# Kernel tuning notes

Hardware: AMD Instinct MI355X
Metric: run time of the kernel (lower is better)

## Reference

```python
"""Hybrid streaming encoder step, YOCO-style dual path.

Layers 0..N_A-1: RMSNorm -> multi-scale retention (RetNet, chunkwise-recurrent, per-token causal) -> residual,
                 RMSNorm -> SwiGLU -> residual.
After layer N_A-1 the residual stream is RMSNorm-ed once and projected to ONE shared K/V (grouped, 4 kv heads)
and per-head log-forget values log f = log_sigmoid(w_f.x + b_f).
Layers N_A..DEPTH-1: RMSNorm -> query proj -> forgetting attention (FoX) over the shared K/V with logit bias
                 F[t]-F[s] (F = cumsum log f), per-token causal, 128-query blocks -> residual; RMSNorm -> SwiGLU -> residual.
Final RMSNorm.

Inputs:
  x_prompt   (BATCH, SEQ, D_MODEL)        first SEQ frames of BATCH new streams (positions 0..SEQ-1)
  x_sample   (DEC_BATCH, DEC_SEQ, D_MODEL) next frames of running streams (positions PAST_LEN..)
  state_ret  (N_A, DEC_BATCH, RET_HEADS, RET_DK, RET_DV)   retention state per A layer
  cache_k    (DEC_BATCH, PAST_LEN, FOX_KV_HEADS, FOX_HD)   shared keys
  cache_v    (DEC_BATCH, PAST_LEN, FOX_KV_HEADS, FOX_HD)   shared values
  cache_logf (DEC_BATCH, PAST_LEN, FOX_HEADS)              shared per-row log-forget values
  then weights.
Output tuple:
  (y_prompt (BATCH,SEQ,D), y_sample (DEC_BATCH,DEC_SEQ,D),
   ret_state_prompt (N_A,BATCH,H,DK,DV), k_prompt (BATCH,SEQ,KVH,HD), v_prompt (BATCH,SEQ,KVH,HD),
   logf_prompt (BATCH,SEQ,FOX_HEADS),
   ret_state_sample (N_A,DEC_BATCH,H,DK,DV), k_sample (DEC_BATCH,DEC_SEQ,KVH,HD), v_sample (DEC_BATCH,DEC_SEQ,KVH,HD),
   logf_sample (DEC_BATCH,DEC_SEQ,FOX_HEADS))
"""
import jax, jax.numpy as jnp
from jax import lax

D_MODEL = 2048
BATCH = 4
SEQ = 8192
DEPTH = 2
DEC_BATCH = 8
DEC_SEQ = 32
PAST_LEN = 1024

CHUNK = 64
N_A = DEPTH // 2
N_B = DEPTH - N_A
RET_HEADS = 8
RET_DK = D_MODEL // RET_HEADS
RET_DV = 2 * D_MODEL // RET_HEADS
RET_QK = RET_HEADS * RET_DK
RET_V = RET_HEADS * RET_DV
ROPE_BASE = 10000.0
FOX_HEADS = 16
FOX_HD = D_MODEL // FOX_HEADS
FOX_KV_HEADS = 4
FOX_GROUP = FOX_HEADS // FOX_KV_HEADS
Q_BLOCK = 128
D_FF = -(-8 * D_MODEL // (3 * 256)) * 256
NORM_EPS = 1e-6
GN_EPS = 1e-5


F32 = jnp.float32


def _rmsnorm(x, g):
    x32 = x.astype(F32)
    y = x32 * lax.rsqrt(jnp.mean(x32 * x32, axis=-1, keepdims=True) + NORM_EPS)
    return (y * g.astype(F32)).astype(x.dtype)


def _swiglu(xn, wg, wu, wd):
    return (jax.nn.silu(xn @ wg) * (xn @ wu)) @ wd


def _rope(x, pos):
    half = x.shape[-1] // 2
    inv = ROPE_BASE ** (-jnp.arange(half, dtype=F32) / half)
    ang = pos.astype(F32)[:, None] * inv[None, :]
    cos = jnp.cos(ang)[None, :, None, :]
    sin = jnp.sin(ang)[None, :, None, :]
    x1, x2 = x[..., :half], x[..., half:]
    return jnp.concatenate([x1 * cos - x2 * sin, x1 * sin + x2 * cos], axis=-1)


def _log_gamma():
    return jnp.log(1.0 - jnp.exp2(-5.0 - jnp.arange(RET_HEADS, dtype=F32)))


def _ret_chunk(S, q, k, v, lg):
    c = q.shape[1]
    idx = jnp.arange(c, dtype=F32)
    diff = idx[:, None] - idx[None, :]
    dmask = jnp.where(diff >= 0, jnp.exp(lg[:, None, None] * jnp.maximum(diff, 0.0)), 0.0)
    scores = jnp.einsum('blhd,bmhd->bhlm', q, k) * dmask[None]
    inner = jnp.einsum('bhlm,bmhe->blhe', scores, v)
    cross = jnp.einsum('blhd,bhde->blhe', q, S) * jnp.exp(lg[None, :] * (idx[:, None] + 1.0))[None, :, :, None]
    kw = jnp.exp(lg[None, :] * (c - 1.0 - idx)[:, None])
    S_new = jnp.exp(lg * c)[None, :, None, None] * S + jnp.einsum('blhd,blhe->bhde', k * kw[None, :, :, None], v)
    return S_new, inner + cross


def _retention(xn, S0, pos, w_in, w_o):
    B, L, _ = xn.shape
    proj = xn @ w_in
    q, k, v, g = jnp.split(proj, [RET_QK, 2 * RET_QK, 2 * RET_QK + RET_V], axis=-1)
    q = _rope(q.reshape(B, L, RET_HEADS, RET_DK).astype(F32), pos)
    k = _rope(k.reshape(B, L, RET_HEADS, RET_DK).astype(F32), pos) * (RET_DK ** -0.5)
    v = v.reshape(B, L, RET_HEADS, RET_DV).astype(F32)
    c = min(CHUNK, L)
    n = L // c
    def to_chunks(t):
        return t.reshape(B, n, c, *t.shape[2:]).swapaxes(0, 1)
    lg = _log_gamma()
    S_fin, o = lax.scan(lambda S, xs: _ret_chunk(S, xs[0], xs[1], xs[2], lg), S0.astype(F32),
                        (to_chunks(q), to_chunks(k), to_chunks(v)))
    o = o.swapaxes(0, 1).reshape(B, L, RET_HEADS, RET_DV)
    mu = jnp.mean(o, axis=-1, keepdims=True)
    var = jnp.mean(jnp.square(o - mu), axis=-1, keepdims=True)
    o = (o - mu) * lax.rsqrt(var + GN_EPS)
    o = o.reshape(B, L, RET_V) * jax.nn.silu(g.astype(F32))
    return o.astype(xn.dtype) @ w_o, S_fin


def _shared_kv(h, norm_kv, w_k, w_v, w_f, b_f):
    B, L, _ = h.shape
    hn = _rmsnorm(h, norm_kv)
    k = (hn @ w_k).reshape(B, L, FOX_KV_HEADS, FOX_HD)
    v = (hn @ w_v).reshape(B, L, FOX_KV_HEADS, FOX_HD)
    logf = jax.nn.log_sigmoid((hn @ w_f).astype(F32) + b_f.astype(F32))
    return k, v, logf


def _fox_block(q, fq, qpos, k, v, fk, kpos):
    s = jnp.einsum('bqkgd,bskd->bkgqs', q, k).astype(F32) * (FOX_HD ** -0.5)
    s = s + jnp.transpose(fq, (0, 2, 3, 1))[..., None] - jnp.transpose(fk, (0, 2, 3, 1))[..., None, :]
    mask = kpos[None, :] <= qpos[:, None]
    p = jax.nn.softmax(jnp.where(mask, s, -jnp.inf), axis=-1)
    return jnp.einsum('bkgqs,bskd->bqkgd', p.astype(v.dtype), v)


def _fox(xn, k, v, F, q_start, w_q, w_o):
    B, Lq, _ = xn.shape
    Lk = k.shape[1]
    q = (xn @ w_q).reshape(B, Lq, FOX_KV_HEADS, FOX_GROUP, FOX_HD)
    Fk = F.reshape(B, Lk, FOX_KV_HEADS, FOX_GROUP)
    Fq = Fk[:, q_start:]
    kpos = jnp.arange(Lk)
    qpos = q_start + jnp.arange(Lq)
    qblk = min(Q_BLOCK, Lq)
    nb = Lq // qblk
    def blocks(t):
        return t.reshape(B, nb, qblk, *t.shape[2:]).swapaxes(0, 1)
    o = lax.map(lambda a: _fox_block(a[0], a[1], a[2], k, v, Fk, kpos),
                (blocks(q), blocks(Fq), qpos.reshape(nb, qblk)))
    o = o.swapaxes(0, 1).reshape(B, Lq, FOX_HEADS * FOX_HD)
    return o @ w_o


def setup_inputs(seed: int = 0) -> dict:
    key = jax.random.key(seed)
    ks = jax.random.split(key, 24)
    def w(k, shape, fan_in):
        return jax.random.normal(k, shape, F32) * (fan_in ** -0.5)
    def gain(k, shape):
        return 1.0 + 0.02 * jax.random.normal(k, shape, F32)
    return {
        'x_prompt': jax.random.normal(ks[0], (BATCH, SEQ, D_MODEL), F32),
        'x_sample': jax.random.normal(ks[1], (DEC_BATCH, DEC_SEQ, D_MODEL), F32),
        'state_ret': 0.5 * jax.random.normal(ks[2], (N_A, DEC_BATCH, RET_HEADS, RET_DK, RET_DV), F32),
        'cache_k': jax.random.normal(ks[3], (DEC_BATCH, PAST_LEN, FOX_KV_HEADS, FOX_HD), F32),
        'cache_v': jax.random.normal(ks[4], (DEC_BATCH, PAST_LEN, FOX_KV_HEADS, FOX_HD), F32),
        'cache_logf': jax.nn.log_sigmoid(4.0 + jax.random.normal(ks[5], (DEC_BATCH, PAST_LEN, FOX_HEADS), F32)),
        'norm_mix': gain(ks[6], (DEPTH, D_MODEL)),
        'norm_ffn': gain(ks[7], (DEPTH, D_MODEL)),
        'norm_kv': gain(ks[8], (D_MODEL,)),
        'norm_final': gain(ks[9], (D_MODEL,)),
        'w_ret_in': w(ks[10], (N_A, D_MODEL, 2 * RET_QK + 2 * RET_V), D_MODEL),
        'w_ret_o': w(ks[11], (N_A, RET_V, D_MODEL), RET_V),
        'w_kv_k': w(ks[12], (D_MODEL, FOX_KV_HEADS * FOX_HD), D_MODEL),
        'w_kv_v': w(ks[13], (D_MODEL, FOX_KV_HEADS * FOX_HD), D_MODEL),
        'w_kv_f': w(ks[14], (D_MODEL, FOX_HEADS), D_MODEL),
        'b_kv_f': jnp.linspace(1.0, 6.0, FOX_HEADS, dtype=F32) + 0.1 * jax.random.normal(ks[15], (FOX_HEADS,), F32),
        'w_fox_q': w(ks[16], (N_B, D_MODEL, FOX_HEADS * FOX_HD), D_MODEL),
        'w_fox_o': w(ks[17], (N_B, FOX_HEADS * FOX_HD, D_MODEL), FOX_HEADS * FOX_HD),
        'w_ffn_gate': w(ks[18], (DEPTH, D_MODEL, D_FF), D_MODEL),
        'w_ffn_up': w(ks[19], (DEPTH, D_MODEL, D_FF), D_MODEL),
        'w_ffn_down': w(ks[20], (DEPTH, D_FF, D_MODEL), D_FF),
    }


def reference(x_prompt, x_sample, state_ret, cache_k, cache_v, cache_logf, norm_mix, norm_ffn, norm_kv,
              norm_final, w_ret_in, w_ret_o, w_kv_k, w_kv_v, w_kv_f, b_kv_f, w_fox_q, w_fox_o,
              w_ffn_gate, w_ffn_up, w_ffn_down):
    Bp, Lp, _ = x_prompt.shape
    Ls = x_sample.shape[1]
    past = cache_k.shape[1]
    pos_p = jnp.arange(Lp)
    pos_s = past + jnp.arange(Ls)
    hp, hs = x_prompt, x_sample
    S_p_list, S_s_list = [], []
    for layer in range(DEPTH):
        if layer < N_A:
            S0p = jnp.zeros((Bp, RET_HEADS, RET_DK, RET_DV), F32)
            yp, Sp = _retention(_rmsnorm(hp, norm_mix[layer]), S0p, pos_p, w_ret_in[layer], w_ret_o[layer])
            ys, Ss = _retention(_rmsnorm(hs, norm_mix[layer]), state_ret[layer], pos_s, w_ret_in[layer], w_ret_o[layer])
            S_p_list.append(Sp)
            S_s_list.append(Ss)
        else:
            if layer == N_A:
                k_p, v_p, lf_p = _shared_kv(hp, norm_kv, w_kv_k, w_kv_v, w_kv_f, b_kv_f)
                k_s, v_s, lf_s = _shared_kv(hs, norm_kv, w_kv_k, w_kv_v, w_kv_f, b_kv_f)
                F_p = jnp.cumsum(lf_p, axis=1)
                k_all = jnp.concatenate([cache_k.astype(k_s.dtype), k_s], axis=1)
                v_all = jnp.concatenate([cache_v.astype(v_s.dtype), v_s], axis=1)
                F_s = jnp.cumsum(jnp.concatenate([cache_logf.astype(F32), lf_s], axis=1), axis=1)
            j = layer - N_A
            yp = _fox(_rmsnorm(hp, norm_mix[layer]), k_p, v_p, F_p, 0, w_fox_q[j], w_fox_o[j])
            ys = _fox(_rmsnorm(hs, norm_mix[layer]), k_all, v_all, F_s, past, w_fox_q[j], w_fox_o[j])
        hp = hp + yp
        hs = hs + ys
        hp = hp + _swiglu(_rmsnorm(hp, norm_ffn[layer]), w_ffn_gate[layer], w_ffn_up[layer], w_ffn_down[layer])
        hs = hs + _swiglu(_rmsnorm(hs, norm_ffn[layer]), w_ffn_gate[layer], w_ffn_up[layer], w_ffn_down[layer])
    y_prompt = _rmsnorm(hp, norm_final)
    y_sample = _rmsnorm(hs, norm_final)
    ret_state_prompt = jnp.stack(S_p_list, axis=0)
    ret_state_sample = jnp.stack(S_s_list, axis=0)
    return (y_prompt, y_sample, ret_state_prompt, k_p, v_p, lf_p, ret_state_sample, k_s, v_s, lf_s)
```

## Files before the change

### kernel.hip

```cpp
#include <hip/hip_runtime.h>
#include <hip/hip_cooperative_groups.h>
#include <cstdio>
#include <cstdint>
namespace cg = cooperative_groups;
__device__ __forceinline__ int opaque_tid() { int t = threadIdx.x; asm volatile("" : "+v"(t)); return t; }
namespace pg8 {
#define PG8_LAS __attribute__((address_space(3)))
typedef unsigned short bf16_t;
typedef short bf16x8 __attribute__((ext_vector_type(8)));
typedef float f32x4 __attribute__((ext_vector_type(4)));
typedef unsigned u32x4 __attribute__((ext_vector_type(4)));
constexpr int BM = 256, BK = 64, HALF = 128, HTB = HALF * BK * 2  , STAGE_BYTES = 8 * HTB, NXCD = 8, WGM = 8;

__host__ __device__ __forceinline__ int lds_byte(int r, int c) { const int st = (r >> 4) * 2 + (c >> 5), rr = r & 15, cc = c & 31, ob = rr * 64 + cc * 2; return st * 1024 + (ob ^ (((ob >> 9) & 1) << 5)); }
__host__ __device__ __forceinline__ void stage_rc(int b, int& R, int& C) { const int st = b / 1024, sb = b % 1024, swz = sb ^ (((sb >> 9) & 1) << 5); R = (st >> 1) * 16 + swz / 64; C = (st & 1) * 32 + (swz % 64) / 2; }
__host__ __device__ __forceinline__ int perm32(int rho) { const int n = rho >> 4, i = rho & 15; return 8 * (i >> 2) + 4 * n + (i & 3); }

struct Unit { int pm, pn; };
struct Gemm { const bf16_t* A; const bf16_t* Bt; int M, N, K, lda; };

struct StaticOrder {
    int nM, nN, nwg, G, c;
    __host__ __device__ void init(int M, int N, int G_, int c_) { nM = M / BM; nN = N / BM; nwg = nM * nN; G = G_; c = c_; }
    __host__ __device__ bool next(int i, Unit& u) const {
        const long L = (long)i * G + c; if (L >= nwg) return false;
        int wgid = (int)L; { const int q = nwg / NXCD, r = nwg % NXCD, xcd = wgid % NXCD, off = wgid / NXCD; wgid = (xcd < r ? xcd * (q + 1) : r * (q + 1) + (xcd - r) * q) + off; }
        const int nig = WGM * nN, gid = wgid / nig, fm = gid * WGM, gsz = (nM - fm) < WGM ? (nM - fm) : WGM;
        u.pm = fm + ((wgid % nig) % gsz); u.pn = (wgid % nig) / gsz; return true;
    }
    __device__ __forceinline__ void a_ready(const Unit&) const {}
    __device__ __forceinline__ void done(const Unit&) const {}
};

__device__ __forceinline__ unsigned cvt_pk_bf16(float lo, float hi) { unsigned r; asm volatile("v_cvt_pk_bf16_f32 %0, %1, %2" : "=v"(r) : "v"(lo), "v"(hi)); return r; }
template <class Epi, class Sched, bool ALIGN_EPI = false, bool SP2 = false>
__device__ __forceinline__ void gemm_phase(PG8_LAS unsigned char* lds, const Gemm g, const Sched& S, const Epi& E) {
    const int tid = opaque_tid(), wid = __builtin_amdgcn_readfirstlane(tid >> 6), lane = tid & 63, wr = wid >> 2, wc = wid & 3, fr = lane & 15, fq = lane >> 4;
    const int K = g.K, nt = K / BK;
    unsigned voffA[2], voffB[2];
#pragma unroll
    for (int i = 0; i < 2; ++i) { int R, C; stage_rc(tid * 16 + i * 8192, R, C); const int Rb = Epi::PERM ? ((R & ~31) + perm32(R & 31)) : R;
        voffA[i] = (unsigned)(R * g.lda + C) * 2u; voffB[i] = (unsigned)(Rb * K + C) * 2u; }
    const size_t kstep = (size_t)(BK * 2);
    const size_t hstep = (size_t)HALF * K * 2, hstepA = (size_t)HALF * g.lda * 2;
    const size_t tstep = 2 * hstep, tstepA = 2 * hstepA;
// ... 536 lines not shown
        const bool more_pass = pass == 0 && it.qb1 != it.qb0, more_item = L + stride < total, last = !more_pass && !more_item;
        SwaItem itn = it; int passn = pass + 1, Ln = L;
        if (!more_pass) { passn = 0; Ln = more_item ? L + stride : L; itn = swa_decode(Ln, nb, nh, nhkv, nqb, nx, nramp, order); }
        const BlockRef<bf16, bf16> nxt = last ? cur : mk_ref(itn, passn, Q, K, V, O, FB);
        causal_swa_block<bf16, bf16>(cur, nxt, 8192, W, lds, S);
        if (last) break;
        cur = nxt; it = itn; pass = passn; L = Ln;
    }
}
}
constexpr size_t WS_WIN = 0, WS_WRO = 50331648, WS_WGU0 = 67108864, WS_WGU1 = 113246208, WS_WDN0 = 159383552, WS_WDN1 = 182452224,
                 WS_WO = 205520896, WS_WKVF = 213909504  , WS_COS = 227540992, WS_SIN = 231735296, WS_FB = 235929600, WS_FS = WS_FB + 2097152, WS_SSQ = WS_FS + 540672  , WS_BAR = WS_SSQ + 396288  ,
                 WS_BIG = 239075328;
constexpr size_t SZ_ROWS2K = (size_t)TALL * DM * 2;
constexpr size_t BIG_XN = 0, BIG_ACT = SZ_ROWS2K, BIG_HKV = BIG_ACT + (size_t)TALL * DFF * 2, BIG_KB = BIG_HKV + SZ_ROWS2K, BIG_VB = BIG_KB + (size_t)TP * 512 * 2,
                 BIG_KALL = BIG_VB + (size_t)TP * 512 * 2, BIG_VALL = BIG_KALL + (size_t)8 * LKS * 512 * 2, BIG_END = BIG_VALL + (size_t)8 * LKS * 512 * 2;
static_assert(BIG_END <= (size_t)TALL * NPROJ * 2, "layer-1 buffers fit in the PROJ region");
constexpr size_t WS_END = WS_BIG + (size_t)TALL * NPROJ * 2;
static_assert(WS_END <= (size_t)1073741824, "workspace fits 1 GiB");
constexpr size_t OUT_Y = 0, OUT_SP = 67633152, OUT_KP = 71827456, OUT_VP = 88604672, OUT_LFP = 105381888, OUT_SS = 105906176, OUT_KS = 114294784, OUT_VS = 114425856, OUT_LFS = 114556928;
constexpr int NWAVES = 8, LDS_BYTES = 149504;

struct Params { const float* in[21]; float* out; unsigned char* ws; };

__device__ __forceinline__ float wave_sum(float v) {
#pragma unroll
    for (int o = 1; o < 64; o <<= 1) v += __shfl_xor(v, o);
    return v;
}
__device__ __forceinline__ float bf2f(unsigned short b) { return __uint_as_float(((unsigned)b) << 16); }
__device__ __forceinline__ unsigned pk2(float lo, float hi) { return pg8::cvt_pk_bf16(lo, hi); }

__device__ __forceinline__ void transpose_item(const float* W, int K, int N, bf16_t* WT, int k0, int n0, int drow0, LAS float* scr, int lane, const float* gain = nullptr) {
#pragma unroll 8
    for (int i = 0; i < 32; ++i) { const int kk = 2 * i + (lane >> 5); scr[kk * 33 + (lane & 31)] = W[(size_t)(k0 + kk) * N + n0 + (lane & 31)] * (gain ? gain[k0 + kk] : 1.f); }
    asm volatile("s_waitcnt lgkmcnt(0)" ::: "memory");
    const int c = lane & 7;
#pragma unroll
    for (int j = 0; j < 4; ++j) { const int n = (lane >> 3) + 8 * j; const LAS float* s = scr + (8 * c) * 33 + n;
        u32x4 o; o.x = pk2(s[0 * 33], s[1 * 33]); o.y = pk2(s[2 * 33], s[3 * 33]); o.z = pk2(s[4 * 33], s[5 * 33]); o.w = pk2(s[6 * 33], s[7 * 33]);
        *(u32x4*)(WT + (size_t)(drow0 + n) * K + k0 + 8 * c) = o; }
    asm volatile("s_waitcnt lgkmcnt(0)" ::: "memory");
}
__device__ __forceinline__ void tr_plain(const float* W, int K, int N, bf16_t* WT, int row_off, LAS float* scr, int item, int lane, const float* gain = nullptr) {
    const int nblk = N / 32, kb = item / nblk, nb = item % nblk; transpose_item(W, K, N, WT, 64 * kb, 32 * nb, row_off + 32 * nb, scr, lane, gain);
}
__device__ __forceinline__ void tr_gu(const float* W, bf16_t* WT, int up, LAS float* scr, int item, int lane, const float* gain) {
    const int nblk = DFF / 32, kb = item / nblk, nb = item % nblk, n0 = 32 * nb; transpose_item(W, DM, DFF, WT, 64 * kb, n0, (n0 >> 7) * 256 + up * 128 + (n0 & 127), scr, lane, gain);
}
template <int MODE  >
__device__ __forceinline__ void rms_row(const float* xrow, const float* g1, bf16_t* o1, const float* g2, bf16_t* o2, float* of, int lane) {
    const f32x4* xr = (const f32x4*)xrow + lane;
    f32x4 v[8]; float s = 0.f;
#pragma unroll
    for (int j = 0; j < 8; ++j) { v[j] = xr[64 * j]; s += (v[j].x * v[j].x + v[j].y * v[j].y) + (v[j].z * v[j].z + v[j].w * v[j].w); }
    const float rs = 1.0f / sqrtf(wave_sum(s) * (1.f / DM) + 1e-6f);
#pragma unroll
    for (int j = 0; j < 8; ++j) { const f32x4 ga = ((const f32x4*)g1)[64 * j + lane]; const f32x4 y = v[j] * rs;
        if (MODE == 2) { ((f32x4*)of)[64 * j + lane] = y * ga; }
        else { u32x2 w; w.x = pk2(y.x * ga.x, y.y * ga.y); w.y = pk2(y.z * ga.z, y.w * ga.w); ((u32x2*)o1)[64 * j + lane] = w;
            if (MODE == 1) { const f32x4 gb = ((const f32x4*)g2)[64 * j + lane]; u32x2 w2; w2.x = pk2(y.x * gb.x, y.y * gb.y); w2.y = pk2(y.z * gb.z, y.w * gb.w); ((u32x2*)o2)[64 * j + lane] = w2; } } }
}

namespace ret {
constexpr int QOFF = 0, KOFF = 33792, STOFF = 67584, VOFF = 101376, POFF = 110592, RS = 528, VS = 144;
typedef short v4i16_t __attribute__((ext_vector_type(4)));
__device__ __forceinline__ bf16x8 frag_rm(const LAS char* base, int stride, int i0, int k0, int fr, int fq) { return *(const LAS bf16x8*)(base + (i0 + fr) * stride + (k0 + 8 * fq) * 2); }
__device__ __forceinline__ s16x4 tr4(const LAS char* p) { return __builtin_bit_cast(s16x4, __builtin_amdgcn_ds_read_tr16_b64_v4i16((LAS v4i16_t*)p)); }
// ... 54 lines not shown
#pragma unroll
            for (int j = 0; j < 2; ++j) { u32x2 w; w.x = pk2(accO[j][0], accO[j][1]); w.y = pk2(accO[j][2], accO[j][3]);
                *(u32x2*)(pout + (size_t)(n * 64 + lrow) * 4096 + h * 512 + es * 64 + 16 * (2 * half + j) + 4 * fq) = w; } }
#pragma unroll
        for (int i = 0; i < 8; ++i) accT[i] = accT[i] * gam;
#pragma unroll
        for (int ks = 0; ks < 2; ++ks) { const int k0 = 32 * ks;
            const bf16x8 yv = frag_tr(lds + VOFF, VS, k0, 16 * lt, fr, fq);
#pragma unroll
            for (int i = 0; i < 8; ++i) { const bf16x8 xk = frag_tr(lds + KOFF, RS, k0, 16 * (8 * half + i), fr, fq); accT[i] = MFMA16(xk, yv, accT[i]); } }
#pragma unroll
        for (int i = 0; i < 8; ++i) { accT[i] = accT[i] * gc1; const int d0 = 16 * (8 * half + i) + 4 * fq;
            u32x2 w; w.x = pk2(accT[i][0], accT[i][1]); w.y = pk2(accT[i][2], accT[i][3]); *(LAS u32x2*)(lds + STOFF + eT * RS + d0 * 2) = w; }
        __syncthreads();
    }
#undef RET_LOAD
#pragma unroll
    for (int i = 0; i < 8; ++i) { const int d0 = 16 * (8 * half + i) + 4 * fq;
#pragma unroll
        for (int r = 0; r < 4; ++r) Sout[(size_t)(d0 + r) * 512 + es * 64 + eT] = accT[i][r]; }
}
}
__device__ __forceinline__ void sample_attn(LAS char* lds, const bf16_t* QBp, const bf16_t* KALL, const bf16_t* VALL, const float* FS, bf16_t* AO) {
    const int tid = opaque_tid(), wid = __builtin_amdgcn_readfirstlane(tid >> 6), lane = tid & 63;
    LAS float* qf = (LAS float*)(lds + wid * 5120); LAS float* pf = qf + 128;
    const int gw = blockIdx.x * NWAVES + wid, NGW = gridDim.x * NWAVES;
    for (int item = gw; item < 8 * 16 * 32; item += NGW) {
        const int b = item >> 9, h = (item >> 5) & 15, qi = item & 31, kvh = h >> 2, qpos = PASTL + qi, row = TP + b * 32 + qi;
        const bf16_t* q = QBp + (size_t)row * DM + h * 128;
        qf[lane] = bf2f(q[lane]); qf[lane + 64] = bf2f(q[lane + 64]);
        asm volatile("s_waitcnt lgkmcnt(0)" ::: "memory");
        const float* F = FS + (size_t)(b * 16 + h) * LKS; const float Fq = F[qpos];
        const bf16_t* Kb = KALL + (size_t)b * LKS * 512 + kvh * 128; const bf16_t* Vb = VALL + (size_t)b * LKS * 512 + kvh * 128;
        float sc[17]; float mx = -1e30f;
#pragma unroll
        for (int t = 0; t < 17; ++t) { const int j = lane + 64 * t; float s = -__builtin_inff();
            if (j <= qpos) { const u32x4* kr = (const u32x4*)(Kb + (size_t)j * 512); float a = 0.f;
#pragma unroll 4
                for (int c8 = 0; c8 < 16; ++c8) { const u32x4 kv = kr[c8]; const LAS f32x4* qq = (const LAS f32x4*)(qf + 8 * c8); const f32x4 q0 = qq[0], q1 = qq[1];
                    a += __uint_as_float(kv.x << 16) * q0.x + __uint_as_float(kv.x & 0xffff0000u) * q0.y + __uint_as_float(kv.y << 16) * q0.z + __uint_as_float(kv.y & 0xffff0000u) * q0.w
                       + __uint_as_float(kv.z << 16) * q1.x + __uint_as_float(kv.z & 0xffff0000u) * q1.y + __uint_as_float(kv.w << 16) * q1.z + __uint_as_float(kv.w & 0xffff0000u) * q1.w; }
                s = a * 0.08838834764831845f + (Fq - F[j]); }
            sc[t] = s; mx = fmaxf(mx, s); }
#pragma unroll
        for (int o = 1; o < 64; o <<= 1) mx = fmaxf(mx, __shfl_xor(mx, o));
        float sum = 0.f;
#pragma unroll
        for (int t = 0; t < 17; ++t) { const float p = __expf(sc[t] - mx); sum += p; pf[lane + 64 * t] = p; }
        sum = wave_sum(sum);
        asm volatile("s_waitcnt lgkmcnt(0)" ::: "memory");
        float o0 = 0.f, o1 = 0.f;
        for (int j = 0; j < PASTL + 32; j += 8) {
            unsigned vv[8]; float p[8];
#pragma unroll
            for (int u = 0; u < 8; ++u) { vv[u] = *(const unsigned*)(Vb + (size_t)(j + u) * 512 + 2 * lane); p[u] = pf[j + u]; }
#pragma unroll
            for (int u = 0; u < 8; ++u) { o0 += p[u] * __uint_as_float(vv[u] << 16); o1 += p[u] * __uint_as_float(vv[u] & 0xffff0000u); } }
        const float inv = 1.0f / sum;
        *(unsigned*)(AO + (size_t)row * DM + h * 128 + 2 * lane) = pk2(o0 * inv, o1 * inv);
        asm volatile("s_waitcnt lgkmcnt(0)" ::: "memory");
    }
}

#define XB_TMO      128
#define XB_XCNT(j)  (256  + 64 * (j))
#define XB_XSUB(j)  (1280 + 64 * (j))
#define XB_XGEN(j)  (2304 + 64 * (j))
#define XB_TOP      3328
#define XB_TOPGEN   3392
#define XCD_BAR_WORDS 3456
#define XB_SPIN_CAP (1u << 18)

__device__ __forceinline__ unsigned xb_ld(unsigned* p)              { return __hip_atomic_load(p, __ATOMIC_RELAXED, __HIP_MEMORY_SCOPE_AGENT); }
__device__ __forceinline__ unsigned xb_add(unsigned* p, unsigned v) { return __hip_atomic_fetch_add(p, v, __ATOMIC_RELAXED, __HIP_MEMORY_SCOPE_AGENT); }
__device__ __forceinline__ unsigned xb_xcc_id() { return (unsigned)__builtin_amdgcn_s_getreg((3 << 11) | 20) & 0xFu; }
#define XB_SPIN(cond, bar) do { unsigned _sp = 0; while (cond) { __builtin_amdgcn_s_sleep(1); \
    if ((++_sp & 255u) == 0u) { if (xb_ld(&(bar)[XB_TMO])) break; if (_sp > XB_SPIN_CAP) { atomicAdd(&(bar)[XB_TMO], 1u); break; } } } } while (0)

struct XcdBarrier {
    unsigned* bar; unsigned x;
    volatile LAS unsigned* st;
};

__device__ __forceinline__ XcdBarrier xcd_barrier_post(unsigned* bar, volatile LAS unsigned* st) {
    XcdBarrier b; b.bar = bar; b.x = xb_xcc_id(); b.st = st;
    if (threadIdx.x == 0) (void)xb_add(&bar[XB_XCNT(b.x)], 1u);
    return b;
}
__device__ __forceinline__ void xcd_barrier_complete(unsigned* bar, unsigned x, unsigned& nloc, unsigned& nx) {
    const unsigned G = gridDim.x * gridDim.y * gridDim.z;
    unsigned sum, cnt, mine, sp = 0u;
    for (;;) {
// ... 15 lines not shown
        __builtin_amdgcn_s_waitcnt(0);
        unsigned nloc = b.st[0], nx = b.st[1];
        if (nloc == 0u) { xcd_barrier_complete(bar, b.x, nloc, nx); b.st[0] = nloc; b.st[1] = nx; }
        const unsigned old = xb_add(&bar[XB_XSUB(b.x)], 1u);
        const unsigned gen = old / nloc;
        if (old + 1u == (gen + 1u) * nloc) {
            __builtin_amdgcn_fence(__ATOMIC_RELEASE, "agent");
            asm volatile("s_waitcnt vmcnt(0)" ::: "memory");
            const unsigned og = xb_add(&bar[XB_TOP], 1u);
            const unsigned tg = og / nx;
            if (og + 1u == (tg + 1u) * nx) xb_add(&bar[XB_TOPGEN], 1u);
            else XB_SPIN(xb_ld(&bar[XB_TOPGEN]) == tg, bar);
            __builtin_amdgcn_fence(__ATOMIC_ACQUIRE, "agent");
            xb_add(&bar[XB_XGEN(b.x)], 1u);
            asm volatile("s_waitcnt vmcnt(0)" ::: "memory");
        } else {
            XB_SPIN(xb_ld(&bar[XB_XGEN(b.x)]) == gen, bar);
            __builtin_amdgcn_fence(__ATOMIC_ACQUIRE, "agent");
            asm volatile("s_waitcnt vmcnt(0)" ::: "memory");
        }
    }
    __syncthreads();
}

#define KARG(i) ((unsigned char*)(((const volatile __attribute__((address_space(4))) unsigned long long*)__builtin_amdgcn_kernarg_segment_ptr())[i]))
#define INF(i) ((const float*)KARG(i))
#define OUTP ((float*)KARG(21))
#define WSP (KARG(22))
#define BIGP (KARG(22) + WS_BIG)
#define PH_IDS const int tid = opaque_tid(), lane = tid & 63, wave = __builtin_amdgcn_readfirstlane(tid >> 6); const int G = gridDim.x, gw = blockIdx.x * NWAVES + wave, NGW = G * NWAVES; const size_t gt = (size_t)blockIdx.x * 512 + tid, NGT = (size_t)G * 512; (void)lane; (void)gw; (void)NGW; (void)gt; (void)NGT

__device__ __forceinline__ void ph_prologue(LAS unsigned char* lds) {
    PH_IDS; unsigned char* ws = WSP;
    bf16_t* WIN = (bf16_t*)(ws + WS_WIN); bf16_t* WRO = (bf16_t*)(ws + WS_WRO); bf16_t* WKVF = (bf16_t*)(ws + WS_WKVF);
    LAS float* scr = (LAS float*)(lds + wave * 16384);
    constexpr int I0 = 32 * 384, I1 = 64 * 64;
    for (int it = gw; it < I0 + I1; it += NGW) { int r = it;
        if (r < I0) { tr_plain(INF(10), DM, NPROJ, WIN, 0, scr, r, lane); continue; } r -= I0;
        tr_plain(INF(11), 4096, DM, WRO, 0, scr, r, lane);
    }
    { const float* wf = INF(14); const float* nkv = INF(8);
      for (size_t i = gt; i < (size_t)256 * DM; i += NGT) { const int r = (int)(i >> 11), k = (int)(i & 2047); WKVF[(size_t)(1024 + r) * DM + k] = r < 16 ? (bf16_t)(pk2(wf[k * 16 + r] * nkv[k], 0.f) & 0xffffu) : (bf16_t)0; }
      float* ssq = (float*)(ws + WS_SSQ); for (size_t i = gt; i < (size_t)3 * TALL; i += NGT) ssq[i] = 0.f; }
    { float* COS = (float*)(ws + WS_COS); float* SIN = (float*)(ws + WS_SIN);
      for (size_t i = gt; i < (size_t)SEQ * 128; i += NGT) { const int pos = (int)(i >> 7), d = (int)(i & 127);
        const float inv = exp2f(-(float)d * (13.287712379549449f / 128.f));
        const double rev = (double)pos * (double)inv * 0.15915494309189535; const float fr = (float)(rev - __builtin_floor(rev));
        COS[i] = __builtin_amdgcn_cosf(fr); SIN[i] = __builtin_amdgcn_sinf(fr); } }
    { const float* x_p = INF(0); const float* x_s = INF(1); const float* nm = INF(6); bf16_t* XN0 = (bf16_t*)OUTP;
      for (int m = gw; m < TALL; m += NGW) rms_row<0>(m < TP ? x_p + (size_t)m * DM : x_s + (size_t)(m - TP) * DM, nm, XN0 + (size_t)m * DM, nullptr, nullptr, nullptr, lane); }
}
template <int JOB> __device__ __forceinline__ void ph_conv(LAS unsigned char* lds) {
    const int tid = opaque_tid(), lane = tid & 63, wave = __builtin_amdgcn_readfirstlane(tid >> 6);
    const int G = gridDim.x, first = G > 16 ? 8 : 0;
    if ((int)blockIdx.x < first) return;
    const int gw = ((int)blockIdx.x - first) * NWAVES + wave, NGW = (G - first) * NWAVES;
    unsigned char* ws = WSP; LAS float* scr = (LAS float*)(lds + wave * 16384);
    constexpr int IG = 32 * 176, ID = 88 * 64, IQ = 32 * 64, IK = 32 * 16;
    if (JOB == 1) {
        bf16_t* WGU0 = (bf16_t*)(ws + WS_WGU0); bf16_t* WDN0 = (bf16_t*)(ws + WS_WDN0);
        for (int it = gw; it < 2 * IG + ID; it += NGW) { int r = it;
            if (r < IG) { tr_gu(INF(18), WGU0, 0, scr, r, lane, INF(7)); continue; } r -= IG;
            if (r < IG) { tr_gu(INF(19), WGU0, 1, scr, r, lane, INF(7)); continue; } r -= IG;
            tr_plain(INF(20), DFF, DM, WDN0, 0, scr, r, lane); }
    } else {
        bf16_t* WGU1 = (bf16_t*)(ws + WS_WGU1); bf16_t* WDN1 = (bf16_t*)(ws + WS_WDN1); bf16_t* WO = (bf16_t*)(ws + WS_WO); bf16_t* WKVF = (bf16_t*)(ws + WS_WKVF);
        for (int it = gw; it < 2 * IQ + 2 * IK + 2 * IG + ID; it += NGW) { int r = it;
            if (r < IQ) { tr_plain(INF(16), DM, DM, WKVF, 1280, scr, r, lane, INF(6) + DM); continue; } r -= IQ;
            if (r < IK) { tr_plain(INF(12), DM, 512, WKVF, 0, scr, r, lane, INF(8)); continue; } r -= IK;
            if (r < IK) { tr_plain(INF(13), DM, 512, WKVF, 512, scr, r, lane, INF(8)); continue; } r -= IK;
            if (r < IQ) { tr_plain(INF(17), DM, DM, WO, 0, scr, r, lane); continue; } r -= IQ;
            if (r < IG) { tr_gu(INF(18) + (size_t)DM * DFF, WGU1, 0, scr, r, lane, INF(7) + DM); continue; } r -= IG;
            if (r < IG) { tr_gu(INF(19) + (size_t)DM * DFF, WGU1, 1, scr, r, lane, INF(7) + DM); continue; } r -= IG;
            tr_plain(INF(20) + (size_t)DFF * DM, DFF, DM, WDN1, 0, scr, r, lane); }
    }
}
__device__ __forceinline__ void ph_retin(LAS unsigned char* lds) {
    unsigned char* ws = WSP;
    pg8::Gemm g{(const bf16_t*)OUTP, (const bf16_t*)(ws + WS_WIN), TALL, NPROJ, DM, DM}; pg8::StaticOrder S; S.init(TALL, NPROJ, (int)gridDim.x, (int)blockIdx.x);
    pg8::EpiRetIn E{(bf16_t*)(ws + WS_BIG), (const float*)(ws + WS_COS), (const float*)(ws + WS_SIN)};
    pg8::gemm_phase<pg8::EpiRetIn, pg8::StaticOrder, true, true>(lds, g, S, E);
}
__device__ __forceinline__ void ph_retention(LAS unsigned char* lds) {
    const int G = gridDim.x;
    for (int it = blockIdx.x; it < 256; it += G) { const int bh = (it & 7) * 4 + (it >> 6), es = (it >> 3) & 7, b = bh >> 3, h = bh & 7;
        ret::ret_item((LAS char*)lds, (const bf16_t*)BIGP + (size_t)b * SEQ * NPROJ, (bf16_t*)OUTP + (size_t)b * SEQ * 4096, 128, 64, h, es, nullptr, OUTP + OUT_SP + (size_t)(b * 8 + h) * 256 * 512); }
    for (int it = blockIdx.x; it < 512; it += G) { const int bh = (it & 7) * 8 + (it >> 6), es = (it >> 3) & 7, b = bh >> 3, h = bh & 7;
        ret::ret_item((LAS char*)lds, (const bf16_t*)BIGP + (size_t)(TP + b * 32) * NPROJ, (bf16_t*)OUTP + (size_t)(TP + b * 32) * 4096, 1, 32, h, es, INF(2) + (size_t)(b * 8 + h) * 256 * 512, OUTP + OUT_SS + (size_t)(b * 8 + h) * 256 * 512); }
}
__device__ __forceinline__ void ph_groupnorm() {
    PH_IDS; bf16_t* PROJ = (bf16_t*)BIGP; const bf16_t* OB = (const bf16_t*)OUTP;
    for (int it = gw; it < TALL * 8; it += NGW) { const int row = it >> 3, h = it & 7;
        bf16_t* op = PROJ + (size_t)row * NPROJ + 4096 + h * 512 + lane * 8; const u32x4 ov = *(const u32x4*)(OB + (size_t)row * 4096 + h * 512 + lane * 8), gv = *(const u32x4*)(op + 4096);
        float o[8], g[8]; const unsigned ow[4] = {ov.x, ov.y, ov.z, ov.w}, gwd[4] = {gv.x, gv.y, gv.z, gv.w};
#pragma unroll
        for (int j = 0; j < 4; ++j) { o[2 * j] = __uint_as_float(ow[j] << 16); o[2 * j + 1] = __uint_as_float(ow[j] & 0xffff0000u); g[2 * j] = __uint_as_float(gwd[j] << 16); g[2 * j + 1] = __uint_as_float(gwd[j] & 0xffff0000u); }
        float s = 0.f;
#pragma unroll
        for (int j = 0; j < 8; ++j) s += o[j];
        const float mu = wave_sum(s) * (1.f / 512.f); float q = 0.f;
#pragma unroll
        for (int j = 0; j < 8; ++j) { o[j] -= mu; q += o[j] * o[j]; }
        const float rstd = 1.0f / sqrtf(wave_sum(q) * (1.f / 512.f) + 1e-5f);
#pragma unroll
        for (int j = 0; j < 8; ++j) o[j] = o[j] * rstd * pg8::silu_f(g[j]);
        u32x4 w; w.x = pk2(o[0], o[1]); w.y = pk2(o[2], o[3]); w.z = pk2(o[4], o[5]); w.w = pk2(o[6], o[7]); *(u32x4*)op = w; }
}
template <bool FIRST, int MROWS = TALL> __device__ __forceinline__ void ph_res_gemm(LAS unsigned char* lds, unsigned char* a_ptr, size_t w_off, int K, int lda, bf16_t* hb, int ssq_idx) {
    unsigned char* ws = WSP; float* Hres = OUTP + OUT_Y;
    pg8::Gemm g{(const bf16_t*)a_ptr, (const bf16_t*)(ws + w_off), MROWS, DM, K, lda}; pg8::StaticOrder S; S.init(MROWS, DM, (int)gridDim.x, (int)blockIdx.x);
    pg8::EpiRes E{FIRST ? INF(0) : Hres, FIRST ? INF(1) : Hres + (size_t)TP * DM, Hres, hb, ssq_idx >= 0 ? (float*)(ws + WS_SSQ) + (size_t)ssq_idx * TALL : nullptr};
    pg8::gemm_phase<pg8::EpiRes, pg8::StaticOrder, true, true>(lds, g, S, E);
}
__device__ __forceinline__ void ph_sample_res(const unsigned char* a_ptr, int lda, size_t w_off, int K, bf16_t* hb, int ssq_idx) {
    const int tid = opaque_tid(), lane = tid & 63, wave = __builtin_amdgcn_readfirstlane(tid >> 6), fr = lane & 15, fq = lane >> 4;
    unsigned char* ws = WSP; float* Hs = OUTP + OUT_Y + (size_t)TP * DM;
    const bf16_t* A = (const bf16_t*)a_ptr; const bf16_t* Wt = (const bf16_t*)(ws + w_off);
    float* ssq = ssq_idx >= 0 ? (float*)(ws + WS_SSQ) + (size_t)ssq_idx * TALL + TP : nullptr;
    for (int it = blockIdx.x; it < 256; it += gridDim.x) {
        const int n0 = (it >> 1) * 16, row = (it & 1) * 128 + 16 * wave + fr;
        const bf16_t* bp = Wt + (size_t)(n0 + fr) * K + 8 * fq; const bf16_t* ap = A + (size_t)row * lda + 8 * fq;
        f32x4 acc = {0.f, 0.f, 0.f, 0.f};
        bf16x8 bA[8], aA[8], bB[8], aB[8];
#define SR_LOAD(B_, A_, kk) do { _Pragma("unroll") for (int s_ = 0; s_ < 8; ++s_) { B_[s_] = *(const bf16x8*)(bp + (kk) + 32 * s_); A_[s_] = *(const bf16x8*)(ap + (kk) + 32 * s_); } } while (0)
#define SR_MMA(B_, A_) do { _Pragma("unroll") for (int s_ = 0; s_ < 8; ++s_) acc = __builtin_amdgcn_mfma_f32_16x16x32_bf16(B_[s_], A_[s_], acc, 0, 0, 0); } while (0)
        SR_LOAD(bA, aA, 0);
        for (int k0 = 0; k0 < K; k0 += 512) {
            SR_LOAD(bB, aB, k0 + 256);
            SR_MMA(bA, aA);
            if (k0 + 512 < K) SR_LOAD(bA, aA, k0 + 512);
            SR_MMA(bB, aB);
        }
#undef SR_LOAD
#undef SR_MMA
        float* o = Hs + (size_t)row * DM + n0 + 4 * fq;
        const f32x4 v = *(const f32x4*)o + acc; *(f32x4*)o = v;
        if (hb) { u32x2 w; w.x = pk2(v[0], v[1]); w.y = pk2(v[2], v[3]); *(u32x2*)(hb + (size_t)(TP + row) * DM + n0 + 4 * fq) = w; }
        if (ssq) { float ss = (v[0] * v[0] + v[1] * v[1]) + (v[2] * v[2] + v[3] * v[3]); ss += __shfl_xor(ss, 16); ss += __shfl_xor(ss, 32);
            if (fq == 0) (void)__hip_atomic_fetch_add(ssq + row, ss, __ATOMIC_RELAXED, __HIP_MEMORY_SCOPE_AGENT); }
// ... 34 lines not shown
        float base = inc - s;
        for (int w = 0; w < wave; ++w) base += wtot[w];
#pragma unroll
        for (int i = 0; i < 16; ++i) { const int j = j0 + i; if (i < per && j < Ls) { const float F = base + v[i];
            if (smp) FS[(size_t)bh * LKS + j] = F; else FB[(size_t)bh * SEQ + j] = -F * 11.313708498984761f; } }
        __syncthreads();
    }
}
__device__ __forceinline__ void ph_attn(unsigned char* lds_raw) {
    unsigned char* ws = WSP; unsigned char* big = ws + WS_BIG;
    fox::attn_phase((char*)lds_raw, (const bf16_t*)(big + BIG_ACT), (const bf16_t*)(big + BIG_KB), (const bf16_t*)(big + BIG_VB), (bf16_t*)(big + BIG_XN), (const float*)(ws + WS_FB));
}
__device__ __forceinline__ void ph_sattn(LAS unsigned char* lds) {
    unsigned char* ws = WSP; unsigned char* big = ws + WS_BIG;
    sample_attn((LAS char*)lds, (const bf16_t*)(big + BIG_ACT), (const bf16_t*)(big + BIG_KALL), (const bf16_t*)(big + BIG_VALL), (const float*)(ws + WS_FS), (bf16_t*)(big + BIG_XN));
}
__device__ __forceinline__ void ph_gateup(LAS unsigned char* lds, const unsigned char* a_ptr, size_t w_off, int ssq_idx) {
    unsigned char* ws = WSP; unsigned char* big = ws + WS_BIG;
    pg8::Gemm g{(const bf16_t*)a_ptr, (const bf16_t*)(ws + w_off), TALL, 2 * DFF, DM, DM}; pg8::StaticOrder S; S.init(TALL, 2 * DFF, (int)gridDim.x, (int)blockIdx.x);
    pg8::EpiSwiglu E{(bf16_t*)(big + BIG_ACT), (const float*)(ws + WS_SSQ) + (size_t)ssq_idx * TALL};
    pg8::gemm_phase<pg8::EpiSwiglu, pg8::StaticOrder, true, true>(lds, g, S, E);
}

__global__ void __launch_bounds__(NWAVES * 64, 2) yoco_fwd(Params P) {
    extern __shared__ __attribute__((aligned(16))) unsigned char lds_raw[];
    cg::grid_group grid = cg::this_grid();
    LAS unsigned char* lds = (LAS unsigned char*)lds_raw;
    volatile LAS unsigned* bst = (volatile LAS unsigned*)(lds + 148480);
    if (opaque_tid() < 2) bst[opaque_tid()] = 0u;
    __syncthreads();
    const XcdBarrier xbar = xcd_barrier_post((unsigned*)(WSP + WS_BAR), bst);
#define GSYNC() xcd_barrier(xbar)
    ph_prologue(lds);                                                                                   grid.sync();
    ph_retin(lds);                                                                                      GSYNC();
    ph_retention(lds);                                                                                  GSYNC();
    ph_groupnorm();                                                                                     GSYNC();
    ph_res_gemm<true>(lds, BIGP + 4096 * 2, WS_WRO, 4096, NPROJ, (bf16_t*)(OUTP + OUT_KP), 0); ph_conv<1>(lds);   GSYNC();
    ph_gateup(lds, (const unsigned char*)(OUTP + OUT_KP), WS_WGU0, 0);                                  GSYNC();
    ph_res_gemm<false>(lds, BIGP + BIG_ACT, WS_WDN0, DFF, DFF, (bf16_t*)(BIGP + BIG_XN), 1); ph_cache_cvt(); ph_conv<2>(lds);   GSYNC();
    ph_kvfq(lds);                                                                                       GSYNC();
    ph_cumsum(lds);                                                                                     GSYNC();
    ph_attn(lds_raw); __syncthreads(); ph_sattn(lds);                                                   GSYNC();
    ph_res_gemm<false, TP>(lds, BIGP + BIG_XN, WS_WO, DM, DM, (bf16_t*)(BIGP + BIG_HKV), 2); ph_sample_res(BIGP + BIG_XN + (size_t)TP * DM * 2, DM, WS_WO, DM, (bf16_t*)(BIGP + BIG_HKV), 2);   GSYNC();
    ph_gateup(lds, BIGP + BIG_HKV, WS_WGU1, 2);                                                         GSYNC();
    ph_res_gemm<false, TP>(lds, BIGP + BIG_ACT, WS_WDN1, DFF, DFF, nullptr, -1); ph_sample_res(BIGP + BIG_ACT + (size_t)TP * DFF * 2, DFF, WS_WDN1, DFF, nullptr, -1);   GSYNC();
    ph_rms<2>(INF(9), 0, nullptr, 0);
}

extern "C" void kernel_launch(void* const* d_in, const int* in_sizes, int n_in, void* d_out, int out_size, void* d_ws, size_t ws_size, hipStream_t stream) {
    static int grid = 0;
    if (grid == 0) {
        if (n_in != 21 || ws_size < WS_END) { fprintf(stderr, "kernel_launch: unexpected n_in %d / ws_size %zu (need %zu)\n", n_in, ws_size, (size_t)WS_END); grid = -1; return; }
        int dev = 0, cus = 0, per_cu = 0;
        (void)hipGetDevice(&dev); (void)hipDeviceGetAttribute(&cus, hipDeviceAttributeMultiprocessorCount, dev);
        if (hipFuncSetAttribute((const void*)yoco_fwd, hipFuncAttributeMaxDynamicSharedMemorySize, LDS_BYTES) != hipSuccess) { fprintf(stderr, "kernel_launch: hipFuncSetAttribute failed\n"); grid = -1; return; }
        if (hipOccupancyMaxActiveBlocksPerMultiprocessor(&per_cu, (const void*)yoco_fwd, NWAVES * 64, LDS_BYTES) != hipSuccess || per_cu < 1) { fprintf(stderr, "kernel_launch: occupancy query says %d\n", per_cu); per_cu = 1; }
        (void)hipGetLastError();
        grid = cus > 0 ? cus : 256;
    }
    if (grid < 0) return;
    if (hipMemsetAsync((char*)d_ws + WS_BAR, 0, XCD_BAR_WORDS * 4, stream) != hipSuccess) { fprintf(stderr, "kernel_launch: memset of the barrier words failed\n"); return; }
    Params p{};
    for (int i = 0; i < 21; ++i) p.in[i] = (const float*)d_in[i];
    p.out = (float*)d_out; p.ws = (unsigned char*)d_ws;
    void* args[] = {&p};
    hipError_t e = hipLaunchCooperativeKernel((const void*)yoco_fwd, dim3(grid), dim3(NWAVES * 64), args, LDS_BYTES, stream);
    if (e != hipSuccess) fprintf(stderr, "cooperative launch failed: %s (grid %d)\n", hipGetErrorString(e), grid);
// ... 2 lines not shown
```

Baseline: 10.19 ms.

## Defer retention out-proj transpose, vectorize sample attention and groupnorm loads

New measurement: 9.870 ms. 1.03x faster.

```diff
diff --git a/kernel.hip b/kernel.hip
--- a/kernel.hip
+++ b/kernel.hip
@@ -10,7 +10,7 @@
 typedef short bf16x8 __attribute__((ext_vector_type(8)));
 typedef float f32x4 __attribute__((ext_vector_type(4)));
 typedef unsigned u32x4 __attribute__((ext_vector_type(4)));
-constexpr int BM = 256, BK = 64, HALF = 128, HTB = HALF * BK * 2  , STAGE_BYTES = 8 * HTB, NXCD = 8, WGM = 8;
+constexpr int BM = 256, BK = 64, HALF = 128, HTB = HALF * BK * 2  , STAGE_BYTES = 8 * HTB, NXCD = 8, WGM = 4;
 
 __host__ __device__ __forceinline__ int lds_byte(int r, int c) { const int st = (r >> 4) * 2 + (c >> 5), rr = r & 15, cc = c & 31, ob = rr * 64 + cc * 2; return st * 1024 + (ob ^ (((ob >> 9) & 1) << 5)); }
 __host__ __device__ __forceinline__ void stage_rc(int b, int& R, int& C) { const int st = b / 1024, sb = b % 1024, swz = sb ^ (((sb >> 9) & 1) << 5); R = (st >> 1) * 16 + swz / 64; C = (st & 1) * 32 + (swz % 64) / 2; }
@@ -613,8 +613,11 @@
 __device__ __forceinline__ unsigned pk2(float lo, float hi) { return pg8::cvt_pk_bf16(lo, hi); }
 
 __device__ __forceinline__ void transpose_item(const float* W, int K, int N, bf16_t* WT, int k0, int n0, int drow0, LAS float* scr, int lane, const float* gain = nullptr) {
-#pragma unroll 8
-    for (int i = 0; i < 32; ++i) { const int kk = 2 * i + (lane >> 5); scr[kk * 33 + (lane & 31)] = W[(size_t)(k0 + kk) * N + n0 + (lane & 31)] * (gain ? gain[k0 + kk] : 1.f); }
+    float wv[32];
+#pragma unroll
+    for (int i = 0; i < 32; ++i) { const int kk = 2 * i + (lane >> 5); wv[i] = W[(size_t)(k0 + kk) * N + n0 + (lane & 31)] * (gain ? gain[k0 + kk] : 1.f); }
+#pragma unroll
+    for (int i = 0; i < 32; ++i) { const int kk = 2 * i + (lane >> 5); scr[kk * 33 + (lane & 31)] = wv[i]; }
     asm volatile("s_waitcnt lgkmcnt(0)" ::: "memory");
     const int c = lane & 7;
 #pragma unroll
@@ -735,32 +738,42 @@
         asm volatile("s_waitcnt lgkmcnt(0)" ::: "memory");
         const float* F = FS + (size_t)(b * 16 + h) * LKS; const float Fq = F[qpos];
         const bf16_t* Kb = KALL + (size_t)b * LKS * 512 + kvh * 128; const bf16_t* Vb = VALL + (size_t)b * LKS * 512 + kvh * 128;
-        float sc[17]; float mx = -1e30f;
-#pragma unroll
+        float mx = -1e30f;
+#pragma unroll 1
         for (int t = 0; t < 17; ++t) { const int j = lane + 64 * t; float s = -__builtin_inff();
-            if (j <= qpos) { const u32x4* kr = (const u32x4*)(Kb + (size_t)j * 512); float a = 0.f;
-#pragma unroll 4
-                for (int c8 = 0; c8 < 16; ++c8) { const u32x4 kv = kr[c8]; const LAS f32x4* qq = (const LAS f32x4*)(qf + 8 * c8); const f32x4 q0 = qq[0], q1 = qq[1];
+            if (j <= qpos) { const u32x4* kr = (const u32x4*)(Kb + (size_t)j * 512); float a = 0.f; u32x4 kvv[16];
+#pragma unroll
+                for (int c8 = 0; c8 < 16; ++c8) kvv[c8] = kr[c8];
+#pragma unroll
+                for (int c8 = 0; c8 < 16; ++c8) { const u32x4 kv = kvv[c8]; const LAS f32x4* qq = (const LAS f32x4*)(qf + 8 * c8); const f32x4 q0 = qq[0], q1 = qq[1];
                     a += __uint_as_float(kv.x << 16) * q0.x + __uint_as_float(kv.x & 0xffff0000u) * q0.y + __uint_as_float(kv.y << 16) * q0.z + __uint_as_float(kv.y & 0xffff0000u) * q0.w
                        + __uint_as_float(kv.z << 16) * q1.x + __uint_as_float(kv.z & 0xffff0000u) * q1.y + __uint_as_float(kv.w << 16) * q1.z + __uint_as_float(kv.w & 0xffff0000u) * q1.w; }
                 s = a * 0.08838834764831845f + (Fq - F[j]); }
-            sc[t] = s; mx = fmaxf(mx, s); }
+            pf[j] = s; mx = fmaxf(mx, s); }
 #pragma unroll
         for (int o = 1; o < 64; o <<= 1) mx = fmaxf(mx, __shfl_xor(mx, o));
         float sum = 0.f;
-#pragma unroll
-        for (int t = 0; t < 17; ++t) { const float p = __expf(sc[t] - mx); sum += p; pf[lane + 64 * t] = p; }
+#pragma unroll 1
+        for (int t = 0; t < 17; ++t) { const float p = __expf(pf[lane + 64 * t] - mx); sum += p; pf[lane + 64 * t] = p; }
         sum = wave_sum(sum);
         asm volatile("s_waitcnt lgkmcnt(0)" ::: "memory");
-        float o0 = 0.f, o1 = 0.f;
-        for (int j = 0; j < PASTL + 32; j += 8) {
-            unsigned vv[8]; float p[8];
-#pragma unroll
-            for (int u = 0; u < 8; ++u) { vv[u] = *(const unsigned*)(Vb + (size_t)(j + u) * 512 + 2 * lane); p[u] = pf[j + u]; }
-#pragma unroll
-            for (int u = 0; u < 8; ++u) { o0 += p[u] * __uint_as_float(vv[u] << 16); o1 += p[u] * __uint_as_float(vv[u] & 0xffff0000u); } }
+        float oa[8];
+#pragma unroll
+        for (int e = 0; e < 8; ++e) oa[e] = 0.f;
+        const int kg = lane >> 4, dg = lane & 15;
+        for (int j = 0; j < PASTL + 32; j += 32) {
+            u32x4 vv[8]; float p[8];
+#pragma unroll
+            for (int u = 0; u < 8; ++u) { vv[u] = *(const u32x4*)(Vb + (size_t)(j + 4 * u + kg) * 512 + 8 * dg); p[u] = pf[j + 4 * u + kg]; }
+#pragma unroll
+            for (int u = 0; u < 8; ++u) { const unsigned w4[4] = {vv[u].x, vv[u].y, vv[u].z, vv[u].w};
+#pragma unroll
+                for (int e = 0; e < 4; ++e) { oa[2 * e] += p[u] * __uint_as_float(w4[e] << 16); oa[2 * e + 1] += p[u] * __uint_as_float(w4[e] & 0xffff0000u); } } }
+#pragma unroll
+        for (int e = 0; e < 8; ++e) { oa[e] += __shfl_xor(oa[e], 16); oa[e] += __shfl_xor(oa[e], 32); }
         const float inv = 1.0f / sum;
-        *(unsigned*)(AO + (size_t)row * DM + h * 128 + 2 * lane) = pk2(o0 * inv, o1 * inv);
+        if (kg == 0) { u32x4 w; w.x = pk2(oa[0] * inv, oa[1] * inv); w.y = pk2(oa[2] * inv, oa[3] * inv); w.z = pk2(oa[4] * inv, oa[5] * inv); w.w = pk2(oa[6] * inv, oa[7] * inv);
+            *(u32x4*)(AO + (size_t)row * DM + h * 128 + 8 * dg) = w; }
         asm volatile("s_waitcnt lgkmcnt(0)" ::: "memory");
     }
 }
@@ -842,13 +855,10 @@
 
 __device__ __forceinline__ void ph_prologue(LAS unsigned char* lds) {
     PH_IDS; unsigned char* ws = WSP;
-    bf16_t* WIN = (bf16_t*)(ws + WS_WIN); bf16_t* WRO = (bf16_t*)(ws + WS_WRO); bf16_t* WKVF = (bf16_t*)(ws + WS_WKVF);
+    bf16_t* WIN = (bf16_t*)(ws + WS_WIN); bf16_t* WKVF = (bf16_t*)(ws + WS_WKVF);
     LAS float* scr = (LAS float*)(lds + wave * 16384);
-    constexpr int I0 = 32 * 384, I1 = 64 * 64;
-    for (int it = gw; it < I0 + I1; it += NGW) { int r = it;
-        if (r < I0) { tr_plain(INF(10), DM, NPROJ, WIN, 0, scr, r, lane); continue; } r -= I0;
-        tr_plain(INF(11), 4096, DM, WRO, 0, scr, r, lane);
-    }
+    constexpr int I0 = 32 * 384;
+    for (int it = gw; it < I0; it += NGW) tr_plain(INF(10), DM, NPROJ, WIN, 0, scr, it, lane);
     { const float* wf = INF(14); const float* nkv = INF(8);
       for (size_t i = gt; i < (size_t)256 * DM; i += NGT) { const int r = (int)(i >> 11), k = (int)(i & 2047); WKVF[(size_t)(1024 + r) * DM + k] = r < 16 ? (bf16_t)(pk2(wf[k * 16 + r] * nkv[k], 0.f) & 0xffffu) : (bf16_t)0; }
       float* ssq = (float*)(ws + WS_SSQ); for (size_t i = gt; i < (size_t)3 * TALL; i += NGT) ssq[i] = 0.f; }
@@ -862,12 +872,15 @@
 }
 template <int JOB> __device__ __forceinline__ void ph_conv(LAS unsigned char* lds) {
     const int tid = opaque_tid(), lane = tid & 63, wave = __builtin_amdgcn_readfirstlane(tid >> 6);
-    const int G = gridDim.x, first = G > 16 ? 8 : 0;
+    const int G = gridDim.x, first = G > 64 ? (JOB == 0 ? 48 : 8) : 0;
     if ((int)blockIdx.x < first) return;
     const int gw = ((int)blockIdx.x - first) * NWAVES + wave, NGW = (G - first) * NWAVES;
     unsigned char* ws = WSP; LAS float* scr = (LAS float*)(lds + wave * 16384);
     constexpr int IG = 32 * 176, ID = 88 * 64, IQ = 32 * 64, IK = 32 * 16;
-    if (JOB == 1) {
+    if (JOB == 0) {
+        bf16_t* WRO = (bf16_t*)(ws + WS_WRO);
+        for (int it = gw; it < 64 * 64; it += NGW) tr_plain(INF(11), 4096, DM, WRO, 0, scr, it, lane);
+    } else if (JOB == 1) {
         bf16_t* WGU0 = (bf16_t*)(ws + WS_WGU0); bf16_t* WDN0 = (bf16_t*)(ws + WS_WDN0);
         for (int it = gw; it < 2 * IG + ID; it += NGW) { int r = it;
             if (r < IG) { tr_gu(INF(18), WGU0, 0, scr, r, lane, INF(7)); continue; } r -= IG;
@@ -900,21 +913,27 @@
 }
 __device__ __forceinline__ void ph_groupnorm() {
     PH_IDS; bf16_t* PROJ = (bf16_t*)BIGP; const bf16_t* OB = (const bf16_t*)OUTP;
-    for (int it = gw; it < TALL * 8; it += NGW) { const int row = it >> 3, h = it & 7;
-        bf16_t* op = PROJ + (size_t)row * NPROJ + 4096 + h * 512 + lane * 8; const u32x4 ov = *(const u32x4*)(OB + (size_t)row * 4096 + h * 512 + lane * 8), gv = *(const u32x4*)(op + 4096);
-        float o[8], g[8]; const unsigned ow[4] = {ov.x, ov.y, ov.z, ov.w}, gwd[4] = {gv.x, gv.y, gv.z, gv.w};
-#pragma unroll
-        for (int j = 0; j < 4; ++j) { o[2 * j] = __uint_as_float(ow[j] << 16); o[2 * j + 1] = __uint_as_float(ow[j] & 0xffff0000u); g[2 * j] = __uint_as_float(gwd[j] << 16); g[2 * j + 1] = __uint_as_float(gwd[j] & 0xffff0000u); }
-        float s = 0.f;
-#pragma unroll
-        for (int j = 0; j < 8; ++j) s += o[j];
-        const float mu = wave_sum(s) * (1.f / 512.f); float q = 0.f;
-#pragma unroll
-        for (int j = 0; j < 8; ++j) { o[j] -= mu; q += o[j] * o[j]; }
-        const float rstd = 1.0f / sqrtf(wave_sum(q) * (1.f / 512.f) + 1e-5f);
-#pragma unroll
-        for (int j = 0; j < 8; ++j) o[j] = o[j] * rstd * pg8::silu_f(g[j]);
-        u32x4 w; w.x = pk2(o[0], o[1]); w.y = pk2(o[2], o[3]); w.z = pk2(o[4], o[5]); w.w = pk2(o[6], o[7]); *(u32x4*)op = w; }
+    for (int it0 = gw * 4; it0 < TALL * 8; it0 += NGW * 4) {
+        u32x4 ovv[4], gvv[4];
+#pragma unroll
+        for (int q = 0; q < 4; ++q) { const int it = it0 + q, row = it >> 3, h = it & 7;
+            ovv[q] = *(const u32x4*)(OB + (size_t)row * 4096 + h * 512 + lane * 8); gvv[q] = *(const u32x4*)(PROJ + (size_t)row * NPROJ + 8192 + h * 512 + lane * 8); }
+#pragma unroll
+        for (int q = 0; q < 4; ++q) { const int it = it0 + q, row = it >> 3, h = it & 7; const u32x4 ov = ovv[q], gv = gvv[q];
+            bf16_t* op = PROJ + (size_t)row * NPROJ + 4096 + h * 512 + lane * 8;
+            float o[8], g[8]; const unsigned ow[4] = {ov.x, ov.y, ov.z, ov.w}, gwd[4] = {gv.x, gv.y, gv.z, gv.w};
+#pragma unroll
+            for (int j = 0; j < 4; ++j) { o[2 * j] = __uint_as_float(ow[j] << 16); o[2 * j + 1] = __uint_as_float(ow[j] & 0xffff0000u); g[2 * j] = __uint_as_float(gwd[j] << 16); g[2 * j + 1] = __uint_as_float(gwd[j] & 0xffff0000u); }
+            float s = 0.f;
+#pragma unroll
+            for (int j = 0; j < 8; ++j) s += o[j];
+            const float mu = wave_sum(s) * (1.f / 512.f); float qq = 0.f;
+#pragma unroll
+            for (int j = 0; j < 8; ++j) { o[j] -= mu; qq += o[j] * o[j]; }
+            const float rstd = 1.0f / sqrtf(wave_sum(qq) * (1.f / 512.f) + 1e-5f);
+#pragma unroll
+            for (int j = 0; j < 8; ++j) o[j] = o[j] * rstd * pg8::silu_f(g[j]);
+            u32x4 w; w.x = pk2(o[0], o[1]); w.y = pk2(o[2], o[3]); w.z = pk2(o[4], o[5]); w.w = pk2(o[6], o[7]); *(u32x4*)op = w; } }
 }
 template <bool FIRST, int MROWS = TALL> __device__ __forceinline__ void ph_res_gemm(LAS unsigned char* lds, unsigned char* a_ptr, size_t w_off, int K, int lda, bf16_t* hb, int ssq_idx) {
     unsigned char* ws = WSP; float* Hres = OUTP + OUT_Y;
@@ -1015,7 +1034,7 @@
     const XcdBarrier xbar = xcd_barrier_post((unsigned*)(WSP + WS_BAR), bst);
 #define GSYNC() xcd_barrier(xbar)
     ph_prologue(lds);                                                                                   grid.sync();
-    ph_retin(lds);                                                                                      GSYNC();
+    ph_retin(lds); ph_conv<0>(lds);                                                                                      GSYNC();
     ph_retention(lds);                                                                                  GSYNC();
     ph_groupnorm();                                                                                     GSYNC();
     ph_res_gemm<true>(lds, BIGP + 4096 * 2, WS_WRO, 4096, NPROJ, (bf16_t*)(OUTP + OUT_KP), 0); ph_conv<1>(lds);   GSYNC();
```
